# Kernel optimization log

Hardware: AMD Instinct MI355X
Metric: run time of the kernel (lower is better)

## Reference

```python
import jax, jax.numpy as jnp
from jax import lax

D_MODEL = 2048
BATCH = 2
SEQ = 4096
DEPTH = 2
DEC_BATCH = 8
DEC_SEQ = 8
PAST_LEN = 16384
PAGE_SIZE = 128

D_A = D_MODEL // 2
DH_A = 128
H_A = D_A // DH_A
D_B = D_MODEL - D_A
DH_B = 64
H_B = D_B // DH_B
LORA_W = 96
LORA_A = 96
LORA_G = 256
B_COLS = 3 * D_B + LORA_W + LORA_A + LORA_G
SPLIT_B = [D_B, 2 * D_B, 3 * D_B, 3 * D_B + LORA_W, 3 * D_B + LORA_W + LORA_A]
IN_COLS = 3 * D_A + B_COLS
POOL_WINDOWS = (2, 4, 8, 16)
N_POOL_GROUPS = len(POOL_WINDOWS)
G_POOL = D_MODEL // N_POOL_GROUPS
POOL_BUF = max(POOL_WINDOWS) - 1
D_FF = 4 * D_MODEL
N_AB = (DEPTH + 1) // 2
N_C = DEPTH // 2
Q_BLOCK = 128
EPS_RMS = 1e-6
EPS_LNX = 64e-5


def rms_norm(x, g):
    xf = x.astype(jnp.float32)
    y = xf * lax.rsqrt(jnp.mean(xf * xf, axis=-1, keepdims=True) + EPS_RMS)
    return (y * g.astype(jnp.float32)).astype(x.dtype)


def adaln(c, w_ada, b_ada):
    mod = jax.nn.silu(c) @ w_ada + b_ada
    return jnp.split(mod[:, None, :], 6, axis=-1)


def modulate(x, g, shift, scale):
    return rms_norm(x, g) * (1 + scale) + shift


def stick_breaking(q, q_pos, k, v, k_pos, bias):
    z = (jnp.einsum('bqhd,bkhd->bhqk', q, k).astype(jnp.float32) * (DH_A ** -0.5)
         + bias.astype(jnp.float32)[None, :, None, None])
    mask = k_pos[None, :] < q_pos[:, None]
    neg = jnp.where(mask, jax.nn.log_sigmoid(-z), 0.0)
    after = lax.cumsum(neg, axis=3, reverse=True) - neg
    w = jnp.where(mask, jnp.exp(jax.nn.log_sigmoid(z) + after), 0.0)
    return jnp.einsum('bhqk,bkhd->bqhd', w.astype(v.dtype), v)


def stick_breaking_prompt(q, k, v, bias):
    Bt, S = q.shape[:2]
    nb = S // Q_BLOCK
    pos = jnp.arange(S, dtype=jnp.int32)
    qb = q.reshape(Bt, nb, Q_BLOCK, H_A, DH_A).transpose(1, 0, 2, 3, 4)
    qpos = pos.reshape(nb, Q_BLOCK)
    out = lax.map(lambda blk: stick_breaking(blk[0], blk[1], k, v, pos, bias), (qb, qpos))
    return out.transpose(1, 0, 2, 3, 4).reshape(Bt, S, H_A, DH_A)


def make_attend(past, bias):
    if past is None:
        return lambda q, k, v: stick_breaking_prompt(q, k, v, bias)
    k_past, v_past = past

    def attend(q, k, v):
        n_past, T = k_past.shape[1], q.shape[1]
        kf = jnp.concatenate([k_past, k], axis=1)
        vf = jnp.concatenate([v_past, v], axis=1)
        q_pos = n_past + jnp.arange(T, dtype=jnp.int32)
        k_pos = jnp.arange(n_past + T, dtype=jnp.int32)
        return stick_breaking(q, q_pos, kf, vf, k_pos, bias)
    return attend


def rwkv7_scan(r, decay, k, v, kk, a, s0):
    def step(S, inp):
        r_t, w_t, k_t, v_t, kk_t, a_t = inp
        sa = jnp.einsum('bhvk,bhk->bhv', S, -kk_t)
        S = (S * w_t[:, :, None, :] + sa[..., None] * (kk_t * a_t)[:, :, None, :]
             + v_t[..., None] * k_t[:, :, None, :])
        return S, jnp.einsum('bhvk,bhk->bhv', S, r_t)
    xs = tuple(jnp.swapaxes(t, 0, 1) for t in (r, decay, k, v, kk, a))
    S, y = lax.scan(step, s0, xs)
    return jnp.swapaxes(y, 0, 1), S


def rwkv7_branch(pb, pb_prev, s0, W, i):
    Bt, T, _ = pb.shape
    f32 = jnp.float32
    heads = lambda t: t.reshape(Bt, T, H_B, DH_B)
    z = pb + W['mu_shift'][i] * (jnp.concatenate([pb_prev, pb[:, :-1]], axis=1) - pb)
    zr, zk, zv, zw, za, zg = jnp.split(z, SPLIT_B, axis=-1)
    w_log = -jax.nn.softplus(-(W['w0'][i] + jnp.tanh(zw) @ W['w_up'][i])) - 0.5
    decay = jnp.exp(-jnp.exp(w_log.astype(f32)))
    a = jax.nn.sigmoid(W['a0'][i] + za @ W['a_up'][i])
    g = jax.nn.sigmoid(zg) @ W['g_up'][i]
    kk = heads((zk * W['k_k'][i]).astype(f32))
    kk = kk * lax.rsqrt(jnp.sum(kk * kk, axis=-1, keepdims=True) + 1e-12)
    k = zk * (1 + (a - 1) * W['k_a'][i])
    r4, k4, v4, a4 = [heads(t.astype(f32)) for t in (zr, k, zv, a)]
    y, s_new = rwkv7_scan(r4, heads(decay), k4, v4, kk, a4, s0.astype(f32))
    mean = jnp.mean(y, axis=-1, keepdims=True)
    var = jnp.mean(jnp.square(y - mean), axis=-1, keepdims=True)
    y = ((y - mean) * lax.rsqrt(var + EPS_LNX)).reshape(Bt, T, D_B) * W['lnx_g'][i] + W['lnx_b'][i]
    bonus = jnp.sum(r4 * k4 * W['r_k'][i], axis=-1, keepdims=True) * v4
    y = y + bonus.reshape(Bt, T, D_B)
    return (y * g).astype(pb.dtype), s_new


def ab_mixer(h, attend, shift_prev, s0, W, i):
    Bt, T, _ = h.shape
    p = h @ W['w_in'][i]
    q = p[..., :D_A].reshape(Bt, T, H_A, DH_A)
    k = p[..., D_A:2 * D_A].reshape(Bt, T, H_A, DH_A)
    v = p[..., 2 * D_A:3 * D_A].reshape(Bt, T, H_A, DH_A)
    o_a = attend(q, k, v).reshape(Bt, T, D_A)
    pb = p[..., 3 * D_A:]
    o_b, s_new = rwkv7_branch(pb, shift_prev[:, None, :], s0, W, i)
    out = jnp.concatenate([o_a, o_b.astype(o_a.dtype)], axis=-1) @ W['w_out'][i]
    return out, k, v, pb[:, -1], s_new


def pool_mixer(ext, n_prev, pos0, w_pool, pool_scale):
    Bt, L, _ = ext.shape
    T = L - n_prev
    xf = ext.astype(jnp.float32)
    csum = jnp.concatenate([jnp.zeros_like(xf[:, :1]), jnp.cumsum(xf, axis=1)], axis=1)
    t_ext = jnp.arange(n_prev, L, dtype=jnp.int32)
    pos = pos0 + jnp.arange(T, dtype=jnp.int32)
    cur = xf[:, n_prev:]
    groups = []
    for gi, wlen in enumerate(POOL_WINDOWS):
        sl = slice(gi * G_POOL, (gi + 1) * G_POOL)
        lo = jnp.maximum(t_ext + 1 - wlen, 0)
        win = csum[:, t_ext + 1, sl] - csum[:, lo, sl]
        cnt = jnp.minimum(wlen, pos + 1).astype(jnp.float32)
        groups.append(win / cnt[None, :, None] - cur[..., sl])
    m = jnp.stack(groups, axis=2)
    y = jnp.einsum('btgc,gcd->btgd', m, w_pool.astype(jnp.float32)).reshape(Bt, T, D_MODEL)
    return (y * pool_scale).astype(ext.dtype)


def mlp(h, w1, w2):
    return jnp.square(jax.nn.relu(h @ w1)) @ w2


def trunk(x, c, pos0, past_kv, shift0, wkv0, pool0, W):
    ks, vs, wkvs, shifts, pools = [], [], [], [], []
    for l in range(DEPTH):
        mod = adaln(c, W['w_ada'][l], W['b_ada'][l])
        g = W['norm_g'][l]
        h = modulate(x, g[0], mod[0], mod[1])
        if l % 2 == 0:
            i = l // 2
            attend = make_attend(None if past_kv is None else past_kv[i], W['sb_bias'][i])
            out, k_new, v_new, sh, s_new = ab_mixer(h, attend, shift0[i], wkv0[i], W, i)
            ks.append(k_new)
            vs.append(v_new)
            shifts.append(sh)
            wkvs.append(s_new)
        else:
            j = l // 2
            ext = jnp.concatenate([pool0[j].astype(h.dtype), h], axis=1)
            out = pool_mixer(ext, pool0[j].shape[1], pos0, W['w_pool'][j], W['pool_scale'][j])
            pools.append(ext[:, -POOL_BUF:])
        x = x + mod[2] * rms_norm(out, g[1])
        h = modulate(x, g[2], mod[3], mod[4])
        x = x + mod[5] * rms_norm(mlp(h, W['w_mlp1'][l], W['w_mlp2'][l]), g[3])
    return (x, jnp.stack(ks, axis=1), jnp.stack(vs, axis=1), jnp.stack(wkvs, axis=0),
            jnp.stack(shifts, axis=0), jnp.stack(pools, axis=0))


def setup_inputs(seed: int = 0) -> dict:
    key = jax.random.key(seed)
    keys = iter(jax.random.split(key, 48))
    f32 = jnp.float32
    nrm = lambda shape, s: jax.random.normal(next(keys), shape, f32) * s
    n_pages = PAST_LEN // PAGE_SIZE
    n_used = DEC_BATCH * n_pages
    n_pool = n_used + (n_used + 3) // 4
    perm = jax.random.permutation(next(keys), n_pool)
    page_table = perm[:n_used].reshape(DEC_BATCH, n_pages).astype(jnp.int32)
    return {
        'x_prompt': nrm((BATCH, SEQ, D_MODEL), 1.0),
        'x_sample': nrm((DEC_BATCH, DEC_SEQ, D_MODEL), 1.0),
        'cache_k': nrm((n_pool, N_AB, PAGE_SIZE, H_A, DH_A), 1.0),
        'cache_v': nrm((n_pool, N_AB, PAGE_SIZE, H_A, DH_A), 1.0),
        'page_table': page_table,
        'state_wkv': nrm((N_AB, DEC_BATCH, H_B, DH_B, DH_B), 1.0),
        'state_shift': nrm((N_AB, DEC_BATCH, B_COLS), 1.0),
        'state_pool': nrm((N_C, DEC_BATCH, POOL_BUF, D_MODEL), 1.0),
        'c_prompt': nrm((BATCH, D_MODEL), 1.0),
        'c_sample': nrm((DEC_BATCH, D_MODEL), 1.0),
        'w_ada': nrm((DEPTH, D_MODEL, 6 * D_MODEL), 0.5 * D_MODEL ** -0.5),
        'b_ada': nrm((DEPTH, 6 * D_MODEL), 0.01),
        'norm_g': 1.0 + nrm((DEPTH, 4, D_MODEL), 0.05),
        'w_in': nrm((N_AB, D_MODEL, IN_COLS), D_MODEL ** -0.5),
        'w_out': nrm((N_AB, D_MODEL, D_MODEL), D_MODEL ** -0.5),
        'sb_bias': -6.0 + nrm((N_AB, H_A), 0.5),
        'mu_shift': jax.random.uniform(next(keys), (N_AB, B_COLS), f32),
        'w0': -1.0 + nrm((N_AB, D_B), 0.5),
        'w_up': nrm((N_AB, LORA_W, D_B), 0.1 * LORA_W ** -0.5),
        'a0': nrm((N_AB, D_B), 0.1),
        'a_up': nrm((N_AB, LORA_A, D_B), 0.1 * LORA_A ** -0.5),
        'g_up': nrm((N_AB, LORA_G, D_B), LORA_G ** -0.5),
        'k_k': 0.85 + nrm((N_AB, D_B), 0.05),
        'k_a': 1.0 + nrm((N_AB, D_B), 0.05),
        'r_k': nrm((N_AB, H_B, DH_B), 0.1),
        'lnx_g': 1.0 + nrm((N_AB, D_B), 0.05),
        'lnx_b': nrm((N_AB, D_B), 0.01),
        'w_pool': nrm((N_C, N_POOL_GROUPS, G_POOL, G_POOL), G_POOL ** -0.5),
        'pool_scale': 1.0 + nrm((N_C, D_MODEL), 0.1),
        'w_mlp1': nrm((DEPTH, D_MODEL, D_FF), D_MODEL ** -0.5),
        'w_mlp2': nrm((DEPTH, D_FF, D_MODEL), D_FF ** -0.5),
    }


def reference(x_prompt, x_sample, cache_k, cache_v, page_table, state_wkv, state_shift, state_pool,
              c_prompt, c_sample, w_ada, b_ada, norm_g, w_in, w_out, sb_bias, mu_shift, w0, w_up, a0,
              a_up, g_up, k_k, k_a, r_k, lnx_g, lnx_b, w_pool, pool_scale, w_mlp1, w_mlp2):
    W = {'w_ada': w_ada, 'b_ada': b_ada, 'norm_g': norm_g, 'w_in': w_in, 'w_out': w_out,
         'sb_bias': sb_bias, 'mu_shift': mu_shift, 'w0': w0, 'w_up': w_up, 'a0': a0, 'a_up': a_up,
         'g_up': g_up, 'k_k': k_k, 'k_a': k_a, 'r_k': r_k, 'lnx_g': lnx_g, 'lnx_b': lnx_b,
         'w_pool': w_pool, 'pool_scale': pool_scale, 'w_mlp1': w_mlp1, 'w_mlp2': w_mlp2}
    bp, bs = x_prompt.shape[0], x_sample.shape[0]
    shift0 = jnp.zeros((N_AB, bp, B_COLS), x_prompt.dtype)
    wkv0 = jnp.zeros((N_AB, bp, H_B, DH_B, DH_B), jnp.float32)
    pool0 = jnp.zeros((N_C, bp, 0, D_MODEL), x_prompt.dtype)
    y_prompt, k_p, v_p, wkv_p, sh_p, pool_p = trunk(x_prompt, c_prompt, 0, None, shift0, wkv0, pool0, W)
    past_len = page_table.shape[1] * PAGE_SIZE
    past_kv = [(cache_k[page_table, i].reshape(bs, past_len, H_A, DH_A),
                cache_v[page_table, i].reshape(bs, past_len, H_A, DH_A)) for i in range(N_AB)]
    y_sample, k_s, v_s, wkv_s, sh_s, pool_s = trunk(x_sample, c_sample, past_len, past_kv,
                                                    state_shift, state_wkv, state_pool, W)
    return (y_prompt, y_sample, k_p, v_p, k_s, v_s, wkv_p, wkv_s, sh_p, sh_s, pool_p, pool_s)
```

## Files before the change

kernel.hip:

```cpp
#include <hip/hip_runtime.h>
#include <cstdio>
#include <cstdint>
namespace pg8 {
#define PG8_LAS __attribute__((address_space(3)))
typedef unsigned short bf16_t;
typedef short bf16x8 __attribute__((ext_vector_type(8)));
typedef float f32x4 __attribute__((ext_vector_type(4)));
typedef unsigned u32x4 __attribute__((ext_vector_type(4)));
constexpr int BM = 256, BK = 64, HALF = 128, HTB = HALF * BK * 2  , STAGE_BYTES = 8 * HTB, NXCD = 8, WGM = 8;

__host__ __device__ __forceinline__ int lds_byte(int r, int c) { const int st = (r >> 4) * 2 + (c >> 5), rr = r & 15, cc = c & 31, ob = rr * 64 + cc * 2; return st * 1024 + (ob ^ (((ob >> 9) & 1) << 5)); }
__host__ __device__ __forceinline__ void stage_rc(int b, int& R, int& C) { const int st = b / 1024, sb = b % 1024, swz = sb ^ (((sb >> 9) & 1) << 5); R = (st >> 1) * 16 + swz / 64; C = (st & 1) * 32 + (swz % 64) / 2; }
__host__ __device__ __forceinline__ int perm32(int rho) { const int n = rho >> 4, i = rho & 15; return 8 * (i >> 2) + 4 * n + (i & 3); }

struct Unit { int pm, pn, kc; };
struct Gemm { const bf16_t* A; const bf16_t* Bt; int M, N, K, lda, ldb; };

struct StaticOrder {
    int nM, nN, nwg, G, c;
    __host__ __device__ void init(int M, int N, int G_, int c_) { nM = M / BM; nN = N / BM; nwg = nM * nN; G = G_; c = c_; }
    __host__ __device__ bool next(int i, Unit& u) const {
        const long L = (long)i * G + c; if (L >= nwg) return false;
        int wgid = (int)L; { const int q = nwg / NXCD, r = nwg % NXCD, xcd = wgid % NXCD, off = wgid / NXCD; wgid = (xcd < r ? xcd * (q + 1) : r * (q + 1) + (xcd - r) * q) + off; }
        const int nig = WGM * nN, gid = wgid / nig, fm = gid * WGM, gsz = (nM - fm) < WGM ? (nM - fm) : WGM;
// ... 389 lines not shown
    __syncthreads();
}


struct Ctx {
    LAS unsigned char* lds; int tid, lane, wave, vcu, G;
    __device__ __forceinline__ const float* in(int i) const { return ((const float* const __attribute__((address_space(4)))*)__builtin_amdgcn_kernarg_segment_ptr())[i]; }
    __device__ __forceinline__ float* outp() const { return ((float* const __attribute__((address_space(4)))*)__builtin_amdgcn_kernarg_segment_ptr())[N_IN]; }
    __device__ __forceinline__ unsigned char* wsp() const { return ((unsigned char* const __attribute__((address_space(4)))*)__builtin_amdgcn_kernarg_segment_ptr())[N_IN + 1]; }
};
template <int CTRL> __device__ __forceinline__ float dpp_f(float x) { return __builtin_bit_cast(float, __builtin_amdgcn_mov_dpp(__builtin_bit_cast(int, x), CTRL, 0xf, 0xf, true)); }
#define readlane_f(x, l) __builtin_bit_cast(float, __builtin_amdgcn_readlane(__builtin_bit_cast(int, (float)(x)), (l)))
__device__ __forceinline__ float wave_sum(float v) {
    v += dpp_f<0xB1>(v); v += dpp_f<0x4E>(v); v += dpp_f<0x141>(v); v += dpp_f<0x140>(v);
    auto s = __builtin_amdgcn_permlane16_swap(__float_as_uint(v), __float_as_uint(v), false, false);
    v = __uint_as_float(s[0]) + __uint_as_float(s[1]);
    auto t = __builtin_amdgcn_permlane32_swap(__float_as_uint(v), __float_as_uint(v), false, false);
    return __uint_as_float(t[0]) + __uint_as_float(t[1]);
}
__device__ __forceinline__ float sigmoidf_(float x) { return 1.f / (1.f + __expf(-x)); }
__device__ __forceinline__ float softplusf_(float x) { return fmaxf(x, 0.f) + log1pf(__expf(-fabsf(x))); }
__device__ __forceinline__ int mod_row(int r) { return r < NPR ? (r >> 12) : 2 + ((r - NPR) >> 3); }
#define WSP(T, off) ((T*)(F.wsp() + (off)))

struct CvtItem { const float* W; bf16* WT; int ldw, ldt, k0, n0; };
__device__ __forceinline__ void item_load(float (&tv)[32], const CvtItem& d, int lane) {
#pragma unroll
    for (int i = 0; i < 32; ++i) tv[i] = __builtin_nontemporal_load(d.W + (size_t)(d.k0 + 2 * i + (lane >> 5)) * d.ldw + d.n0 + (lane & 31));
}
__device__ __forceinline__ void item_store(const float (&tv)[32], const CvtItem& d, LAS float* scr, int lane) {
#pragma unroll
    for (int i = 0; i < 32; ++i) scr[(2 * i + (lane >> 5)) * 33 + (lane & 31)] = tv[i];
    LDS_WAIT(); asm volatile("" ::: "memory");
    const int c = lane & 7;
#pragma unroll
    for (int j = 0; j < 4; ++j) { const int n = (lane >> 3) + 8 * j; const LAS float* s = scr + (8 * c) * 33 + n;
        u32x4 o; o.x = cvt_pk_bf16(s[0 * 33], s[1 * 33]); o.y = cvt_pk_bf16(s[2 * 33], s[3 * 33]); o.z = cvt_pk_bf16(s[4 * 33], s[5 * 33]); o.w = cvt_pk_bf16(s[6 * 33], s[7 * 33]);
        *(GAS u32x4*)(d.WT + (size_t)(d.n0 + n) * d.ldt + d.k0 + 8 * c) = o; }
    LDS_WAIT(); asm volatile("" ::: "memory");
}
constexpr int IT_IN = 32 * 206, IT_OUT = 32 * 64, IT_W1 = 32 * 256, IT_W2 = 128 * 64, IT_PL = 8 * 16, NIT_ALL = IT_IN + IT_OUT + 2 * IT_W1 + 2 * IT_W2 + 4 * IT_PL;
__device__ __forceinline__ CvtItem item_decode(Ctx& F, int it) {
    int r = it; CvtItem d; int N;
    if (r < IT_IN) { d.W = F.in(I_WIN); d.WT = WSP(bf16, WS_WIN); N = INCOLS; d.ldt = DM; }
    else if ((r -= IT_IN) < IT_OUT) { d.W = F.in(I_WOUT); d.WT = WSP(bf16, WS_WOUT); N = DM; d.ldt = DM; }
    else if ((r -= IT_OUT) < 2 * IT_W1) { const int l = r / IT_W1; r -= l * IT_W1; d.W = F.in(I_W1) + (size_t)l * DM * DFF; d.WT = WSP(bf16, WS_W1) + (size_t)l * DFF * DM; N = DFF; d.ldt = DM; }
    else if ((r -= 2 * IT_W1) < 2 * IT_W2) { const int l = r / IT_W2; r -= l * IT_W2; d.W = F.in(I_W2) + (size_t)l * DFF * DM; d.WT = WSP(bf16, WS_W2) + (size_t)l * DM * DFF; N = DM; d.ldt = DFF; }
    else { r -= 2 * IT_W2; const int g = r / IT_PL; r -= g * IT_PL; d.W = F.in(I_WPOOL) + (size_t)g * 512 * 512; d.WT = WSP(bf16, WS_WPOOL) + (size_t)(g * 512) * DM + g * 512; N = 512; d.ldt = DM; }
    const int nblk = N / 32, kb = r / nblk, nb = r - kb * nblk;
    d.ldw = N; d.k0 = 64 * kb; d.n0 = 32 * nb; return d;
}
__device__ __forceinline__ void convert_run(Ctx& F, int first, int stride, int lim, LAS float* scr) {
    int it = first; if (it >= lim) return;
    float ta[32], tb[32]; CvtItem da = item_decode(F, it), db = da; item_load(ta, da, F.lane);
    for (;;) {
        const int i2 = it + stride; const bool h2 = i2 < lim; if (h2) { db = item_decode(F, i2); item_load(tb, db, F.lane); }
        item_store(ta, da, scr, F.lane); if (!h2) break;
        const int i3 = i2 + stride; const bool h3 = i3 < lim; if (h3) { da = item_decode(F, i3); item_load(ta, da, F.lane); }
        item_store(tb, db, scr, F.lane); if (!h3) break;
        it = i3; }
}
constexpr int NCVT = 40, N_HIDE = 24000;
__device__ __forceinline__ void phase_prologue(Ctx& F) {
    LAS float* scr = (LAS float*)(F.lds + F.wave * 16384);
    const int gw = F.vcu * NWAVES + F.wave, NGW = F.G * NWAVES;
    convert_run(F, gw, NGW, IT_IN, scr);
    if (F.G > NCVT + 8) convert_run(F, IT_IN + N_HIDE + gw, NGW, NIT_ALL, scr); else convert_run(F, IT_IN + gw, NGW, NIT_ALL, scr);
    for (int i = F.vcu * NTHR + F.tid; i < 3072 * 64; i += F.G * NTHR) {
        const int kc = i / 3072, n = i - kc * 3072, reg = n >> 10, nn = n & 1023;
        float v[8];
        if (reg == 0) {
#pragma unroll
            for (int j = 0; j < 8; ++j) { const int k = 8 * kc + j; v[j] = (k < 96) ? F.in(I_WUP)[(size_t)k * 1024 + nn] : 0.f; } }
        else if (reg == 1) {
#pragma unroll
            for (int j = 0; j < 8; ++j) { const int k = 8 * kc + j - 96; v[j] = (k >= 0 && k < 96) ? F.in(I_AUP)[(size_t)k * 1024 + nn] : 0.f; } }
        else {
#pragma unroll
            for (int j = 0; j < 8; ++j) { const int k = 8 * kc + j - 192; v[j] = (k >= 0 && k < 256) ? F.in(I_GUP)[(size_t)k * 1024 + nn] : 0.f; } }
        u32x4 o; o.x = cvt_pk_bf16(v[0], v[1]); o.y = cvt_pk_bf16(v[2], v[3]); o.z = cvt_pk_bf16(v[4], v[5]); o.w = cvt_pk_bf16(v[6], v[7]);
        *(GAS u32x4*)(WSP(bf16, WS_LWT) + (size_t)n * 512 + 8 * kc) = o;
    }
    __syncthreads();
    LAS float* sc = (LAS float*)F.lds;
    LAS float* part = (LAS float*)(F.lds + 81920);
    for (int i = F.tid; i < NMR * DM; i += NTHR) { const int r = i >> 11, k = i & 2047; const float c = r < 2 ? F.in(I_CP)[r * DM + k] : F.in(I_CS)[(r - 2) * DM + k]; sc[i] = c / (1.f + __expf(-c)); }
    __syncthreads();
    float* MOD = WSP(float, WS_MOD);
    float* MODP = WSP(float, WS_G);
    for (int u = F.vcu; u < 512; u += F.G) {
        const bool whole = u < 256; const int task = whole ? u : 256 + ((u - 256) >> 1), kh = whole ? 0 : (u - 256) & 1, klen = whole ? 256 : 128;
        const int l = task / 192, cb = (task - l * 192) * 64;
        const float* W = F.in(I_WADA) + (size_t)l * DM * 12288 + cb + F.lane;
        float acc[NMR];
#pragma unroll
        for (int r = 0; r < NMR; ++r) acc[r] = 0.f;
        const int kbeg = kh * 1024 + F.wave * klen;
        for (int k = kbeg; k < kbeg + klen; k += 16) {
            float wv[16];
#pragma unroll
            for (int j = 0; j < 16; ++j) wv[j] = __builtin_nontemporal_load(W + (size_t)(k + j) * 12288);
#pragma unroll
            for (int j = 0; j < 16; j += 4)
#pragma unroll
                for (int r = 0; r < NMR; ++r) { const f32x4 s = *(const LAS f32x4*)(sc + r * DM + k + j); acc[r] += (s.x * wv[j] + s.y * wv[j + 1]) + (s.z * wv[j + 2] + s.w * wv[j + 3]); }
        }
#pragma unroll
        for (int r = 0; r < NMR; ++r) part[(F.wave * NMR + r) * 64 + F.lane] = acc[r];
        __syncthreads();
        for (int i = F.tid; i < NMR * 64; i += NTHR) { const int r = i >> 6, c = i & 63; float s = 0.f;
#pragma unroll
            for (int w = 0; w < NWAVES; ++w) s += part[(w * NMR + r) * 64 + c];
            if (kh == 0) s += F.in(I_BADA)[l * 12288 + cb + c];
            if (whole) MOD[(size_t)(l * NMR + r) * 12288 + cb + c] = s; else MODP[((size_t)kh * NMR + r) * 8192 + (cb - 4096) + c] = s; }
        __syncthreads();
    }
}

struct Row { f32x4 v[8]; };
__device__ __forceinline__ void row_load(Row& R, const float* p, int lane) {
#pragma unroll
    for (int j = 0; j < 8; ++j) R.v[j] = *(const GAS f32x4*)(p + j * 256 + lane * 4);
}
__device__ __forceinline__ void row_load_bf16(Row& R, const bf16* p, int lane) {
#pragma unroll
    for (int j = 0; j < 8; ++j) { const u32x2 w = *(const GAS u32x2*)(p + j * 256 + lane * 4);
        R.v[j] = (f32x4){__uint_as_float(w.x << 16), __uint_as_float(w.x & 0xffff0000u), __uint_as_float(w.y << 16), __uint_as_float(w.y & 0xffff0000u)}; }
}
__device__ __forceinline__ float row_sumsq(const Row& R) { float s = 0.f;
#pragma unroll
    for (int j = 0; j < 8; ++j) s += (R.v[j].x * R.v[j].x + R.v[j].y * R.v[j].y) + (R.v[j].z * R.v[j].z + R.v[j].w * R.v[j].w);
    return wave_sum(s); }
__device__ __forceinline__ const float* x_in_row(Ctx& F, int r) { return r < NPR ? F.in(I_XP) + (size_t)r * DM : F.in(I_XS) + (size_t)(r - NPR) * DM; }
__device__ __forceinline__ void row_modulate(Row& H, const Row& X, float rstd, const float* g, const float* shift, const float* scale, int lane) {
#pragma unroll
    for (int j = 0; j < 8; ++j) { const int c = j * 256 + lane * 4; const f32x4 gg = *(const GAS f32x4*)(g + c), sh = *(const GAS f32x4*)(shift + c), sc = *(const GAS f32x4*)(scale + c);
        H.v[j] = X.v[j] * rstd * gg * (sc + 1.f) + sh; }
}
__device__ __forceinline__ void row_store_bf16(const Row& H, bf16* p, int lane) {
#pragma unroll
    for (int j = 0; j < 8; ++j) { u32x2 w; w.x = cvt_pk_bf16(H.v[j].x, H.v[j].y); w.y = cvt_pk_bf16(H.v[j].z, H.v[j].w); *(GAS u32x2*)(p + j * 256 + lane * 4) = w; }
}
__device__ __forceinline__ void row_store_f32(const Row& H, float* p, int lane) {
#pragma unroll
    for (int j = 0; j < 8; ++j) *(GAS f32x4*)(p + j * 256 + lane * 4) = H.v[j];
}
__device__ __forceinline__ void row_store_f32_nt(const Row& H, float* p, int lane) {
#pragma unroll
    for (int j = 0; j < 8; ++j) __builtin_nontemporal_store(H.v[j], (GAS f32x4*)(p + j * 256 + lane * 4));
}
struct RowB { u32x2 w[8]; };
__device__ __forceinline__ void rowb_load(RowB& R, const bf16* p, int lane) {
#pragma unroll
    for (int j = 0; j < 8; ++j) R.w[j] = *(const GAS u32x2*)(p + j * 256 + lane * 4);
}
__device__ __forceinline__ void rowb_cvt(Row& R, const RowB& B) {
#pragma unroll
    for (int j = 0; j < 8; ++j) R.v[j] = (f32x4){__uint_as_float(B.w[j].x << 16), __uint_as_float(B.w[j].x & 0xffff0000u), __uint_as_float(B.w[j].y << 16), __uint_as_float(B.w[j].y & 0xffff0000u)};
}
constexpr int PSET_FLOATS = 3 * DM;
static_assert(NSM == 64 && 3 * PSET_FLOATS * 4 + 7 * DM * 4 <= RING_BYTES, "row phases: 8 workgroups x 8 waves take the sample rows; three parameter sets in LDS");
template <int KIND, int L> __device__ __forceinline__ void stage_row_params(Ctx& F) {
    const float* MOD = WSP(float, WS_MOD); const float* ng = F.in(I_NG) + (size_t)L * 4 * DM;
    const int nset = F.vcu < 64 ? 3 : 2;
#define RP_LD4(p) (*(const GAS f32x4*)(p))
    for (int i = F.tid; i < nset * (DM / 4); i += NTHR) {
        const int s = i >> 9, c = (i & 511) * 4, mr = s < 2 ? s : 2 + (F.vcu >> 3);
        const float* m = MOD + (size_t)(L * NMR + mr) * 12288;
        f32x4 v0 = {0.f, 0.f, 0.f, 0.f}, v1 = v0, v2 = v0;
        if (KIND == 0) { v1 = RP_LD4(ng + c) * (RP_LD4(m + DM + c) + 1.f); v2 = RP_LD4(m + c); }
        else if (KIND == 1) { v0 = RP_LD4(m + 2 * DM + c) * RP_LD4(ng + DM + c); v1 = RP_LD4(ng + 2 * DM + c) * (RP_LD4(m + 4 * DM + c) + 1.f); v2 = RP_LD4(m + 3 * DM + c); }
        else { v0 = RP_LD4(m + 5 * DM + c) * RP_LD4(ng + 3 * DM + c);
               if (KIND == 2) { const float* m1 = MOD + (size_t)(1 * NMR + mr) * 12288; v1 = RP_LD4(F.in(I_NG) + (size_t)4 * DM + c) * (RP_LD4(m1 + DM + c) + 1.f); v2 = RP_LD4(m1 + c); } }
        LAS float* d = (LAS float*)F.lds + s * PSET_FLOATS + c;
        *(LAS f32x4*)d = v0; *(LAS f32x4*)(d + DM) = v1; *(LAS f32x4*)(d + 2 * DM) = v2;
    }
#undef RP_LD4
    __syncthreads();
}
__device__ __forceinline__ const LAS float* row_pset(Ctx& F, int r) { return (const LAS float*)F.lds + (r < NPR ? (r >> 12) : 2) * PSET_FLOATS; }
__device__ __forceinline__ void row_residual_l(Row& X, const Row& O, const LAS float* ps, int lane) {
    const float rstd = rsqrtf(row_sumsq(O) * (1.f / DM) + EPS_RMS);
#pragma unroll
    for (int j = 0; j < 8; ++j) { const f32x4 gt = *(const LAS f32x4*)(ps + j * 256 + lane * 4); X.v[j] = X.v[j] + gt * (O.v[j] * rstd); }
}
__device__ __forceinline__ void row_modulate_l(Row& H, const Row& X, const LAS float* ps, int lane) {
    const float rstd = rsqrtf(row_sumsq(X) * (1.f / DM) + EPS_RMS);
#pragma unroll
    for (int j = 0; j < 8; ++j) { const int c = j * 256 + lane * 4; const f32x4 a = *(const LAS f32x4*)(ps + DM + c), sh = *(const LAS f32x4*)(ps + 2 * DM + c); H.v[j] = X.v[j] * rstd * a + sh; }
}
__device__ __forceinline__ void phase_mod0(Ctx& F) {
    stage_row_params<0, 0>(F);
    const int gw = F.vcu * NWAVES + F.wave, NGW = F.G * NWAVES, samp = (F.vcu < 64 && F.wave == 0) ? NPR + F.vcu : NTOK; bf16* Hb = WSP(bf16, WS_H);
    Row Xn; row_load(Xn, x_in_row(F, gw), F.lane);
    for (int r = gw; r < NPR; r += NGW) {
        Row X = Xn, H; const int rn = r + NGW, rp = rn < NPR ? rn : (samp < NTOK ? samp : r);
        row_load(Xn, x_in_row(F, rp), F.lane);
        row_modulate_l(H, X, row_pset(F, r), F.lane);
        row_store_bf16(H, Hb + (size_t)r * DM, F.lane);
    }
    if (samp < NTOK) { Row H; row_modulate_l(H, Xn, row_pset(F, samp), F.lane); row_store_bf16(H, Hb + (size_t)samp * DM, F.lane); }
}
__device__ __forceinline__ void row_residual(Row& X, const Row& O, const float* ga, const float* gate, int lane) {
    const float rstd = rsqrtf(row_sumsq(O) * (1.f / DM) + EPS_RMS);
#pragma unroll
    for (int j = 0; j < 8; ++j) { const int c = j * 256 + lane * 4; const f32x4 gg = *(const GAS f32x4*)(ga + c), gt = *(const GAS f32x4*)(gate + c); X.v[j] = X.v[j] + gt * (O.v[j] * rstd * gg); }
}
template <int NK> __device__ __forceinline__ void row_load_out(Ctx& F, Row& O, int r, int lane) {
    if (r < NPR) { const bf16* op = WSP(bf16, WS_OUT) + (size_t)r * DM;
#pragma unroll
        for (int j = 0; j < 8; ++j) { const u32x2 w = *(const GAS u32x2*)(op + j * 256 + lane * 4);
            O.v[j] = (f32x4){__uint_as_float(w.x << 16), __uint_as_float(w.x & 0xffff0000u), __uint_as_float(w.y << 16), __uint_as_float(w.y & 0xffff0000u)}; }
        return; }
    const float* pp = WSP(float, WS_PART) + (size_t)(r - NPR) * DM;
    row_load(O, pp, lane);
    for (int kc = 1; kc < NK; ++kc) { Row T; row_load(T, pp + (size_t)kc * 64 * DM, lane);
#pragma unroll
        for (int j = 0; j < 8; ++j) O.v[j] += T.v[j]; }
}
__device__ __forceinline__ f32x4 ld_bf4(const bf16* p) { const u32x2 w = *(const GAS u32x2*)p; return (f32x4){__uint_as_float(w.x << 16), __uint_as_float(w.x & 0xffff0000u), __uint_as_float(w.y << 16), __uint_as_float(w.y & 0xffff0000u)}; }
__device__ __forceinline__ void row_load_pool(Ctx& F, Row& O, int r, int lane) {
    if (r < NPR && (r & (SEQ - 1)) >= PBUF) { const bf16* op = WSP(bf16, WS_OUT) + (size_t)r * DM + lane * 4;
#pragma unroll
        for (int j8 = 0; j8 < 8; ++j8) { const int wlen = 2 << (j8 >> 1);
            const f32x4 cur = ld_bf4(op + j8 * 256); f32x4 sum = cur;
#pragma unroll
            for (int j = 1; j < wlen; ++j) sum += ld_bf4(op + j8 * 256 - (size_t)j * DM);
            O.v[j8] = sum * (1.f / (float)wlen) - cur; }
    } else if (r < NPR) { const int t = r & (SEQ - 1); const bf16* op = WSP(bf16, WS_OUT) + (size_t)r * DM + lane * 4;
#pragma unroll
        for (int j8 = 0; j8 < 8; ++j8) { const int wlen = 2 << (j8 >> 1), n = (t + 1) < wlen ? (t + 1) : wlen;
            const f32x4 cur = ld_bf4(op + j8 * 256); f32x4 sum = cur;
            for (int j = 1; j < n; ++j) sum += ld_bf4(op + j8 * 256 - (size_t)j * DM);
            O.v[j8] = sum * (1.f / (float)n) - cur; }
    } else { const int rs = r - NPR, b = rs >> 3, t = rs & 7; const float* pp = WSP(float, WS_PART) + lane * 4;
#pragma unroll
        for (int j8 = 0; j8 < 8; ++j8) { const int wlen = 2 << (j8 >> 1); f32x4 cur = {0.f, 0.f, 0.f, 0.f}, sum = {0.f, 0.f, 0.f, 0.f};
#pragma unroll
            for (int j = 0; j < wlen; ++j) { const int tj = t - j, pr = tj >= 0 ? rs - j : 64 + b * PBUF + PBUF + tj;
                const f32x4 g = *(const GAS f32x4*)(pp + (size_t)pr * DM + j8 * 256) + *(const GAS f32x4*)(pp + (size_t)(256 + pr) * DM + j8 * 256);
                sum += g; if (j == 0) cur = g; }
            O.v[j8] = sum * (1.f / (float)wlen) - cur; }
    }
}
template <int NK> __device__ __forceinline__ void sample_row_gather(Ctx& F, Row& O, int s) {
    constexpr int PER = NK / 8; const float* pp = WSP(float, WS_PART) + ((size_t)(F.wave * PER) * 64 + s) * DM; Row T[PER];
#pragma unroll
    for (int k = 0; k < PER; ++k) row_load(T[k], pp + (size_t)k * 64 * DM, F.lane);
    O = T[0];
#pragma unroll
    for (int k = 1; k < PER; ++k)
#pragma unroll
        for (int j = 0; j < 8; ++j) O.v[j] += T[k].v[j];
    LAS float* sl = (LAS float*)F.lds + 3 * PSET_FLOATS;
    if (F.wave > 0) {
#pragma unroll
        for (int j = 0; j < 8; ++j) *(LAS f32x4*)(sl + (F.wave - 1) * DM + j * 256 + F.lane * 4) = O.v[j]; }
    __syncthreads();
    if (F.wave == 0) {
#pragma unroll
        for (int w = 0; w < 7; ++w)
#pragma unroll
            for (int j = 0; j < 8; ++j) O.v[j] += *(const LAS f32x4*)(sl + w * DM + j * 256 + F.lane * 4); }
}
template <int L> __device__ __forceinline__ void phase_postmix(Ctx& F) {
    stage_row_params<1, L>(F);
    const int gw = F.vcu * NWAVES + F.wave, NGW = F.G * NWAVES, samp = (F.vcu < 64 && F.wave == 0) ? NPR + F.vcu : NTOK;
    bf16* Hb = WSP(bf16, WS_H); bf16* XR = WSP(bf16, WS_XR); const bf16* OUTb = WSP(bf16, WS_OUT);
    Row Xf; RowB Xb, Ob;
    if (L == 0) { row_load(Xf, x_in_row(F, gw), F.lane); rowb_load(Ob, OUTb + (size_t)gw * DM, F.lane); } else rowb_load(Xb, XR + (size_t)gw * DM, F.lane);
    for (int r = gw; r < NPR; r += NGW) {
        Row X, O, H; const int rn = r + NGW, rp = rn < NPR ? rn : (samp < NTOK ? samp : r), ro = rn < NPR ? rn : r;
        if (L == 0) { X = Xf; rowb_cvt(O, Ob); row_load(Xf, x_in_row(F, rp), F.lane); rowb_load(Ob, OUTb + (size_t)ro * DM, F.lane); }
        else { rowb_cvt(X, Xb); rowb_load(Xb, XR + (size_t)rp * DM, F.lane); row_load_pool(F, O, r, F.lane); }
        const LAS float* ps = row_pset(F, r);
        row_residual_l(X, O, ps, F.lane);
        row_store_bf16(X, XR + (size_t)r * DM, F.lane);
        row_modulate_l(H, X, ps, F.lane);
        row_store_bf16(H, Hb + (size_t)r * DM, F.lane);
    }
    Row Og; if (L == 0 && F.vcu < 64) sample_row_gather<8>(F, Og, F.vcu);
    if (samp < NTOK) { Row X, O, H; if (L == 0) { X = Xf; O = Og; } else { rowb_cvt(X, Xb); row_load_pool(F, O, samp, F.lane); }
        const LAS float* ps = row_pset(F, samp);
        row_residual_l(X, O, ps, F.lane);
        row_store_bf16(X, XR + (size_t)samp * DM, F.lane);
        row_modulate_l(H, X, ps, F.lane);
        row_store_bf16(H, Hb + (size_t)samp * DM, F.lane); }
}
template <int L> __device__ __forceinline__ void phase_postmlp(Ctx& F) {
    stage_row_params<L == 0 ? 2 : 3, L>(F);
    const int gw = F.vcu * NWAVES + F.wave, NGW = F.G * NWAVES, samp = (F.vcu < 64 && F.wave == 0) ? NPR + F.vcu : NTOK;
    bf16* XR = WSP(bf16, WS_XR); const bf16* OUTb = WSP(bf16, WS_OUT);
    RowB Xb, Ob; rowb_load(Xb, XR + (size_t)gw * DM, F.lane); rowb_load(Ob, OUTb + (size_t)gw * DM, F.lane);
    for (int r = gw; r < NPR; r += NGW) {
        Row X, O; const int rn = r + NGW, rp = rn < NPR ? rn : (samp < NTOK ? samp : r), ro = rn < NPR ? rn : r;
        rowb_cvt(X, Xb); rowb_cvt(O, Ob); rowb_load(Xb, XR + (size_t)rp * DM, F.lane); rowb_load(Ob, OUTb + (size_t)ro * DM, F.lane);
        const LAS float* ps = row_pset(F, r);
        row_residual_l(X, O, ps, F.lane);
        if (L == 0) {
            row_store_bf16(X, XR + (size_t)r * DM, F.lane);
            Row H; row_modulate_l(H, X, ps, F.lane);
            row_store_bf16(H, WSP(bf16, WS_H) + (size_t)r * DM, F.lane);
            const int t = r & (SEQ - 1); if (t >= SEQ - PBUF) row_store_f32(H, F.outp() + O_PLP + ((size_t)(r >> 12) * PBUF + (t - (SEQ - PBUF))) * DM, F.lane);
        } else row_store_f32_nt(X, F.outp() + O_YP + (size_t)r * DM, F.lane);
    }
    Row Og; if (F.vcu < 64) sample_row_gather<32>(F, Og, F.vcu);
    if (samp < NTOK) { Row X, O = Og; rowb_cvt(X, Xb);
        const LAS float* ps = row_pset(F, samp); const int rs = samp - NPR;
        row_residual_l(X, O, ps, F.lane);
        if (L == 0) {
            row_store_bf16(X, XR + (size_t)samp * DM, F.lane);
            Row H; row_modulate_l(H, X, ps, F.lane);
            row_store_bf16(H, WSP(bf16, WS_H) + (size_t)samp * DM, F.lane);
            row_store_f32(H, F.outp() + O_PLS + ((size_t)(rs >> 3) * PBUF + 7 + (rs & 7)) * DM, F.lane);
        } else row_store_f32_nt(X, F.outp() + O_YS + (size_t)rs * DM, F.lane); }
    if (L == 0) {
        const float* SP = F.in(I_SPOOL); bf16* Hb = WSP(bf16, WS_H);
        for (int i = F.vcu * NTHR + F.tid; i < DBAT * PBUF * 512; i += F.G * NTHR) { const int c4 = (i & 511) * 4, bi = i >> 9, b = bi / PBUF, k = bi - b * PBUF;
            const f32x4 v = *(const GAS f32x4*)(SP + (size_t)bi * DM + c4); u32x2 w; w.x = cvt_pk_bf16(v.x, v.y); w.y = cvt_pk_bf16(v.z, v.w);
            *(GAS u32x2*)(Hb + (size_t)(NTOK + bi) * DM + c4) = w;
            if (k >= 8) *(GAS f32x4*)(F.outp() + O_PLS + ((size_t)b * PBUF + (k - 8)) * DM + c4) = v; }
    }
}

__device__ __forceinline__ void phase_kv_prep(Ctx& F) {
    { const float* MODP = WSP(float, WS_G); float* MOD = WSP(float, WS_MOD);
      for (int i = F.vcu * NTHR + F.tid; i < NMR * 8192; i += F.G * NTHR) { const int r = i >> 13, c = i & 8191; MOD[(size_t)(1 * NMR + r) * 12288 + 4096 + c] = MODP[(size_t)r * 8192 + c] + MODP[((size_t)NMR + r) * 8192 + c]; } }
    const float* P = WSP(float, WS_P);
    for (int i = F.vcu * NTHR + F.tid; i < (NBATCH + DBAT) * BCOLS; i += F.G * NTHR) {
        const int b = i / BCOLS, c = i - b * BCOLS; const int r = b < NBATCH ? b * SEQ + SEQ - 1 : NPR + (b - NBATCH) * DSEQ + DSEQ - 1;
        F.outp()[(b < NBATCH ? O_SHP + (size_t)b * BCOLS : O_SHS + (size_t)(b - NBATCH) * BCOLS) + c] = (b < NBATCH && c < 3072) ? ldbf(WSP(bf16, WS_PBH) + (size_t)r * 3072 + c) : P[(size_t)r * PBLD + c];
    }
    { const int gw = F.vcu * NWAVES + F.wave, NGW = F.G * NWAVES; const float* mu = F.in(I_MU); bf16* LA = WSP(bf16, WS_LA);
      for (int r = gw; r < NTOK; r += NGW) {
        const float* pb = P + (size_t)r * PBLD; const float* prev; bool hp;
        if (r < NPR) { const int t = r & (SEQ - 1); hp = t > 0; prev = pb - PBLD; }
        else { const int rs = r - NPR, b = rs >> 3, t = rs & 7; hp = true; prev = t > 0 ? pb - PBLD : F.in(I_SSH) + (size_t)b * BCOLS; }
        float v[8];
        { const int c0 = 3072 + F.lane * 8; const bool act = F.lane < 56; const f32x4 z4 = {0.f, 0.f, 0.f, 0.f};
          f32x4 pa = z4, pc = z4, qa = z4, qc = z4, ma = z4, mc = z4;
          if (act) { pa = *(const GAS f32x4*)(pb + c0); pc = *(const GAS f32x4*)(pb + c0 + 4); ma = *(const GAS f32x4*)(mu + c0); mc = *(const GAS f32x4*)(mu + c0 + 4);
                     if (hp) { qa = *(const GAS f32x4*)(prev + c0); qc = *(const GAS f32x4*)(prev + c0 + 4); } }
          const f32x4 za = pa + ma * (qa - pa), zc = pc + mc * (qc - pc);
          const float kz = F.lane < 12 ? 2.f : 1.f;
#pragma unroll
          for (int j = 0; j < 8; ++j) { const float z = j < 4 ? za[j & 3] : zc[j & 3]; const float sg = 1.f / (1.f + __expf(-kz * z));
              v[j] = !act ? 0.f : (F.lane < 12 ? 2.f * sg - 1.f : (F.lane < 24 ? z : sg)); } }
        u32x4 o; o.x = cvt_pk_bf16(v[0], v[1]); o.y = cvt_pk_bf16(v[2], v[3]); o.z = cvt_pk_bf16(v[4], v[5]); o.w = cvt_pk_bf16(v[6], v[7]);
        *(GAS u32x4*)(LA + (size_t)r * 512 + F.lane * 8) = o;
      } }
}
__device__ __forceinline__ void phase_rwkv_prep(Ctx& F) {
    const float* P = WSP(float, WS_P); const float* LWO = WSP(float, WS_LWO);
    const int gw = F.vcu * NWAVES + F.wave, NGW = F.G * NWAVES;
    float* RWV = WSP(float, WS_RWV); float* SCL = WSP(float, WS_SCL);
    const float* mu = F.in(I_MU);
    for (int u = gw; u < NSM * 4; u += NGW) {
        const int r = NPR + (u >> 2), hq = u & 3;
        const float* pb = P + (size_t)r * PBLD; const float* prev; const bool hp = true;
        { const int rs = r - NPR, b = rs >> 3, t = rs & 7; prev = t > 0 ? pb - PBLD : F.in(I_SSH) + (size_t)b * BCOLS; }
        const float* lw = LWO + (size_t)r * 3072;
        float pr[4], pk[4], pv[4], qr_[4], qk[4], qv[4], lwl[4], lal[4], lgl[4];
#pragma unroll
        for (int i = 0; i < 4; ++i) { const int col = (hq * 4 + i) * 64 + F.lane;
            pr[i] = pb[col]; pk[i] = pb[1024 + col]; pv[i] = pb[2048 + col];
            qr_[i] = hp ? prev[col] : 0.f; qk[i] = hp ? prev[1024 + col] : 0.f; qv[i] = hp ? prev[2048 + col] : 0.f;
            lwl[i] = lw[col]; lal[i] = lw[1024 + col]; lgl[i] = lw[2048 + col]; }
#pragma unroll
        for (int i = 0; i < 4; ++i) { const int h = hq * 4 + i, col = h * 64 + F.lane;
            const float zr = pr[i] + mu[col] * (qr_[i] - pr[i]), zk = pk[i] + mu[1024 + col] * (qk[i] - pk[i]), zv = pv[i] + mu[2048 + col] * (qv[i] - pv[i]);
            const float wl = F.in(I_W0)[col] + lwl[i], al = F.in(I_A0)[col] + lal[i], gl = lgl[i];
            const float wlog = -softplusf_(-wl) - 0.5f, decay = __expf(-__expf(wlog));
            const float a = sigmoidf_(al);
            const float kkr = zk * F.in(I_KK)[col], kk = kkr * rsqrtf(wave_sum(kkr * kkr) + 1e-12f);
            const float k = zk * (1.f + (a - 1.f) * F.in(I_KA)[col]);
            const float bb = kk * a;
            const float bonus = wave_sum(zr * k * F.in(I_RK)[col]), beta = wave_sum(bb * zr), kappa = wave_sum(k * zr);
            float* base = RWV + ((size_t)r * HB + h) * 512;
            base[F.lane] = decay; base[64 + F.lane] = kk; base[128 + F.lane] = bb; base[192 + F.lane] = k; base[256 + F.lane] = zr; base[320 + F.lane] = zv; base[384 + F.lane] = decay * zr;
            if (F.lane == 0) { float* s_ = SCL + ((size_t)r * HB + h) * 4; s_[0] = beta; s_[1] = kappa; s_[2] = bonus; s_[3] = 0.f; }
        }
    }
}

namespace sba {
typedef short bf16x8 __attribute__((ext_vector_type(8)));
typedef short s16x4 __attribute__((ext_vector_type(4)));
typedef float f32x16 __attribute__((ext_vector_type(16)));
constexpr int SHM = 16384, LDQ = 1024;
#define SB_KSWZ(row, colB) ((row) * 256 + ((colB) ^ (((row) & 7) << 4)))
#define SB_SBAR() __builtin_amdgcn_sched_barrier(0)
__device__ __forceinline__ int v_st(int k, int c) { const int kk = (k & ~0xC) | ((k & 4) << 1) | ((k & 8) >> 1); return ((kk >> 3) * 4 + (c >> 5)) * 512 + ((kk & 7) * 32 + (c & 31)) * 2; }
__device__ __forceinline__ int v_rd_base(int lane) { return ((lane & 3) << 3) | (((lane >> 2) & 3) << 6) | (((lane >> 4) & 1) << 5) | (((lane >> 5) & 1) << 8); }
__device__ __forceinline__ int crow(int r, int hi) { return (r & 3) + 8 * (r >> 2) + 4 * hi; }
__device__ __forceinline__ void qkt(f32x16& p0, f32x16& p1, const char* Kt, int r32, int hi, const bf16x8* qr) {
    p0 = f32x16{}; p1 = f32x16{};
    const char* kb[4];
#pragma unroll
    for (int dd = 0; dd < 4; ++dd) kb[dd] = Kt + SB_KSWZ(r32, (dd * 16 + hi * 8) * 2);
#pragma unroll
    for (int d0 = 0; d0 < 8; ++d0) { const char* a = kb[d0 & 3] + (d0 >> 2) * 128;
        const bf16x8 b0 = *reinterpret_cast<const bf16x8*>(a);
        const bf16x8 b1 = *reinterpret_cast<const bf16x8*>(a + 32 * 256);
        p0 = __builtin_amdgcn_mfma_f32_32x32x16_bf16(b0, qr[d0], p0, 0, 0, 0);
        p1 = __builtin_amdgcn_mfma_f32_32x32x16_bf16(b1, qr[d0], p1, 0, 0, 0); }
}
__device__ __forceinline__ void pv_tile(f32x16* o, int vb0, bf16x8 pa0, bf16x8 pa1, bf16x8 pa2, bf16x8 pa3) {
#define SB_TRRD(dst, off) asm volatile("ds_read_b64_tr_b16 %0, %1 offset:%2" : "=&v"(dst) : "v"(vb0), "i"(off) : "memory")
#define SB_PV_D0(d0) do { s16x4 l0, l1, l2, l3, h0, h1, h2, h3; constexpr int b_ = (d0) * 512; \
        SB_TRRD(l0, b_); SB_TRRD(h0, b_ + 2048); SB_TRRD(l1, b_ + 4096); SB_TRRD(h1, b_ + 6144); SB_TRRD(l2, b_ + 8192); SB_TRRD(h2, b_ + 10240); SB_TRRD(l3, b_ + 12288); SB_TRRD(h3, b_ + 14336); \
// ... 874 lines not shown
```

Measured before the change: 2.073 ms.

## Split adaLN modulation GEMV over K into eight slices with deferred reduction

Restructures the adaLN shift/scale/gate matvec so each work unit handles 256 columns and a 256-wide K slice, giving 768 units instead of 512 mixed whole/half units. Each unit computes silu(c) for its slice only, loads weights as float4 per lane, and writes partial sums to a workspace. Those partials are summed with the bias later, in kv_prep for MOD and directly in the layer-0 row-parameter staging. This aims for better load balance and wider memory accesses. In exchange it adds partial-sum workspace traffic and repeated reductions in the consumers.

Result: no change. 2.068 ms (-0.2%).

```diff
diff --git a/kernel.hip b/kernel.hip
--- a/kernel.hip
+++ b/kernel.hip
@@ -495,37 +495,33 @@
         *(GAS u32x4*)(WSP(bf16, WS_LWT) + (size_t)n * 512 + 8 * kc) = o;
     }
     __syncthreads();
-    LAS float* sc = (LAS float*)F.lds;
-    LAS float* part = (LAS float*)(F.lds + 81920);
-    for (int i = F.tid; i < NMR * DM; i += NTHR) { const int r = i >> 11, k = i & 2047; const float c = r < 2 ? F.in(I_CP)[r * DM + k] : F.in(I_CS)[(r - 2) * DM + k]; sc[i] = c / (1.f + __expf(-c)); }
-    __syncthreads();
-    float* MOD = WSP(float, WS_MOD);
-    float* MODP = WSP(float, WS_G);
-    for (int u = F.vcu; u < 512; u += F.G) {
-        const bool whole = u < 256; const int task = whole ? u : 256 + ((u - 256) >> 1), kh = whole ? 0 : (u - 256) & 1, klen = whole ? 256 : 128;
-        const int l = task / 192, cb = (task - l * 192) * 64;
-        const float* W = F.in(I_WADA) + (size_t)l * DM * 12288 + cb + F.lane;
-        float acc[NMR];
-#pragma unroll
-        for (int r = 0; r < NMR; ++r) acc[r] = 0.f;
-        const int kbeg = kh * 1024 + F.wave * klen;
-        for (int k = kbeg; k < kbeg + klen; k += 16) {
-            float wv[16];
-#pragma unroll
-            for (int j = 0; j < 16; ++j) wv[j] = __builtin_nontemporal_load(W + (size_t)(k + j) * 12288);
-#pragma unroll
-            for (int j = 0; j < 16; j += 4)
-#pragma unroll
-                for (int r = 0; r < NMR; ++r) { const f32x4 s = *(const LAS f32x4*)(sc + r * DM + k + j); acc[r] += (s.x * wv[j] + s.y * wv[j + 1]) + (s.z * wv[j + 2] + s.w * wv[j + 3]); }
+    LAS float* scs = (LAS float*)F.lds;
+    LAS float* part = (LAS float*)(F.lds + 16384);
+    float* PARTM = WSP(float, WS_G);
+    for (int su = F.vcu; su < 768; su += F.G) {
+        const int task = su >> 3, ke = su & 7, l = task / 48, cb = (task - l * 48) * 256;
+        for (int i = F.tid; i < NMR * 256; i += NTHR) { const int r = i >> 8, k = ke * 256 + (i & 255); const float c = r < 2 ? F.in(I_CP)[r * DM + k] : F.in(I_CS)[(r - 2) * DM + k]; scs[i] = c / (1.f + __expf(-c)); }
+        __syncthreads();
+        const float* W = F.in(I_WADA) + ((size_t)l * DM + ke * 256 + F.wave * 32) * 12288 + cb + F.lane * 4;
+        f32x4 acc[NMR];
+#pragma unroll
+        for (int r = 0; r < NMR; ++r) acc[r] = (f32x4){0.f, 0.f, 0.f, 0.f};
+        for (int k = 0; k < 32; k += 8) {
+            f32x4 wv[8];
+#pragma unroll
+            for (int j = 0; j < 8; ++j) wv[j] = __builtin_nontemporal_load((const GAS f32x4*)(W + (size_t)(k + j) * 12288));
+#pragma unroll
+            for (int j = 0; j < 8; j += 4)
+#pragma unroll
+                for (int r = 0; r < NMR; ++r) { const f32x4 sv = *(const LAS f32x4*)(scs + r * 256 + F.wave * 32 + k + j); acc[r] += (wv[j] * sv.x + wv[j + 1] * sv.y) + (wv[j + 2] * sv.z + wv[j + 3] * sv.w); }
         }
 #pragma unroll
-        for (int r = 0; r < NMR; ++r) part[(F.wave * NMR + r) * 64 + F.lane] = acc[r];
+        for (int r = 0; r < NMR; ++r) *(LAS f32x4*)(part + (F.wave * NMR + r) * 256 + F.lane * 4) = acc[r];
         __syncthreads();
-        for (int i = F.tid; i < NMR * 64; i += NTHR) { const int r = i >> 6, c = i & 63; float s = 0.f;
-#pragma unroll
-            for (int w = 0; w < NWAVES; ++w) s += part[(w * NMR + r) * 64 + c];
-            if (kh == 0) s += F.in(I_BADA)[l * 12288 + cb + c];
-            if (whole) MOD[(size_t)(l * NMR + r) * 12288 + cb + c] = s; else MODP[((size_t)kh * NMR + r) * 8192 + (cb - 4096) + c] = s; }
+        for (int i = F.tid; i < NMR * 64; i += NTHR) { const int r = i >> 6, c4 = (i & 63) * 4; f32x4 sm = *(const LAS f32x4*)(part + r * 256 + c4);
+#pragma unroll
+            for (int w = 1; w < NWAVES; ++w) sm += *(const LAS f32x4*)(part + (w * NMR + r) * 256 + c4);
+            *(GAS f32x4*)(PARTM + ((size_t)ke * 2 * NMR + l * NMR + r) * 12288 + cb + c4) = sm; }
         __syncthreads();
     }
 }
@@ -581,7 +577,11 @@
         const int s = i >> 9, c = (i & 511) * 4, mr = s < 2 ? s : 2 + (F.vcu >> 3);
         const float* m = MOD + (size_t)(L * NMR + mr) * 12288;
         f32x4 v0 = {0.f, 0.f, 0.f, 0.f}, v1 = v0, v2 = v0;
-        if (KIND == 0) { v1 = RP_LD4(ng + c) * (RP_LD4(m + DM + c) + 1.f); v2 = RP_LD4(m + c); }
+        if (KIND == 0) {
+            const float* pm = WSP(float, WS_G) + (size_t)mr * 12288; f32x4 sh = RP_LD4(F.in(I_BADA) + c), scl = RP_LD4(F.in(I_BADA) + DM + c);
+#pragma unroll
+            for (int ke = 0; ke < 8; ++ke) { sh += RP_LD4(pm + (size_t)ke * 2 * NMR * 12288 + c); scl += RP_LD4(pm + (size_t)ke * 2 * NMR * 12288 + DM + c); }
+            v1 = RP_LD4(ng + c) * (scl + 1.f); v2 = sh; }
         else if (KIND == 1) { v0 = RP_LD4(m + 2 * DM + c) * RP_LD4(ng + DM + c); v1 = RP_LD4(ng + 2 * DM + c) * (RP_LD4(m + 4 * DM + c) + 1.f); v2 = RP_LD4(m + 3 * DM + c); }
         else { v0 = RP_LD4(m + 5 * DM + c) * RP_LD4(ng + 3 * DM + c);
                if (KIND == 2) { const float* m1 = MOD + (size_t)(1 * NMR + mr) * 12288; v1 = RP_LD4(F.in(I_NG) + (size_t)4 * DM + c) * (RP_LD4(m1 + DM + c) + 1.f); v2 = RP_LD4(m1 + c); } }
@@ -737,8 +737,12 @@
 }
 
 __device__ __forceinline__ void phase_kv_prep(Ctx& F) {
-    { const float* MODP = WSP(float, WS_G); float* MOD = WSP(float, WS_MOD);
-      for (int i = F.vcu * NTHR + F.tid; i < NMR * 8192; i += F.G * NTHR) { const int r = i >> 13, c = i & 8191; MOD[(size_t)(1 * NMR + r) * 12288 + 4096 + c] = MODP[(size_t)r * 8192 + c] + MODP[((size_t)NMR + r) * 8192 + c]; } }
+    { const float* PM = WSP(float, WS_G); float* MOD = WSP(float, WS_MOD);
+      for (int i = F.vcu * NTHR + F.tid; i < 2 * NMR * 12288 / 4; i += F.G * NTHR) { const int row = i / 3072, c4 = (i - row * 3072) * 4, l = row / NMR;
+          f32x4 sm = *(const GAS f32x4*)(F.in(I_BADA) + (size_t)l * 12288 + c4);
+#pragma unroll
+          for (int ke = 0; ke < 8; ++ke) sm += *(const GAS f32x4*)(PM + ((size_t)ke * 2 * NMR + row) * 12288 + c4);
+          *(GAS f32x4*)(MOD + (size_t)row * 12288 + c4) = sm; } }
     const float* P = WSP(float, WS_P);
     for (int i = F.vcu * NTHR + F.tid; i < (NBATCH + DBAT) * BCOLS; i += F.G * NTHR) {
         const int b = i / BCOLS, c = i - b * BCOLS; const int r = b < NBATCH ? b * SEQ + SEQ - 1 : NPR + (b - NBATCH) * DSEQ + DSEQ - 1;
```
